# Kernel tuning notes

Measured on AMD Instinct MI355X. Metric: run time of the kernel, lower is better.

Reference implementation:

```python
"""One inference step (DEPTH layers) of a hybrid decoder with parallel gated token mixers.

Per layer (sandwich RMSNorm around every sub-layer, Conformer-style macaron FFNs):
  x = x + 0.5 * RMSNorm_post(SwiGLU_1(RMSNorm_pre(x)))
  h = RMSNorm(x); u = h @ W_in  (single combined projection, columns partitioned as
      [A_b | A_c | A_x | B_x | B_gate | gate_A | gate_B])
      branch A (short gated conv): yA = W_outA( A_b * dwconv3( A_c * A_x ) )
      branch B (Griffin recurrent block): yB = W_outB( gelu(B_gate) * RG-LRU( dwconv4(B_x) ) )
      m = (sigmoid(gate_A) * yA + sigmoid(gate_B) * yB) @ W_o
  x = x + RMSNorm_post(m)
  x = x + 0.5 * RMSNorm_post(SwiGLU_2(RMSNorm_pre(x)))
16 learned meta tokens are prepended to every prompt sequence and dropped from y_prompt.

Inputs:
  x_prompt      (BATCH, SEQ, D_MODEL)
  x_sample      (DEC_BATCH, DEC_SEQ, D_MODEL)
  state_conv_a  (DEPTH, DEC_BATCH, CONV_A_W-1, D_CONV)  last rows of A_c*A_x (conv-A input)
  state_conv_b  (DEPTH, DEC_BATCH, CONV_B_W-1, D_RNN)   last rows of B_x (conv-B input)
  state_rglru   (DEPTH, DEC_BATCH, D_RNN)               RG-LRU hidden state
  meta_tokens   (N_META, D_MODEL), then per-layer weights with leading DEPTH axis.
Output tuple:
  (y_prompt (BATCH, SEQ, D_MODEL),
   y_sample (DEC_BATCH, DEC_SEQ, D_MODEL),
   new_conv_a_prompt (DEPTH, BATCH, CONV_A_W-1, D_CONV),
   new_conv_b_prompt (DEPTH, BATCH, CONV_B_W-1, D_RNN),
   new_rglru_prompt  (DEPTH, BATCH, D_RNN),
   new_conv_a_sample (DEPTH, DEC_BATCH, CONV_A_W-1, D_CONV),
   new_conv_b_sample (DEPTH, DEC_BATCH, CONV_B_W-1, D_RNN),
   new_rglru_sample  (DEPTH, DEC_BATCH, D_RNN))
"""
import jax, jax.numpy as jnp
from jax import lax

D_MODEL = 1024
BATCH = 8
SEQ = 2048
DEPTH = 1
DEC_BATCH = 128
DEC_SEQ = 1

N_META = 16
D_CONV = D_MODEL
CONV_A_W = 3
D_RNN = D_MODEL
N_RNN_HEADS = 16
RNN_HEAD_DIM = D_RNN // N_RNN_HEADS
CONV_B_W = 4
RG_C = 8.0
D_FF = 2816
D_IN = 3 * D_CONV + 2 * D_RNN + 2 * D_MODEL
EPS = 1e-6


def _rmsnorm(x, g):
    xf = x.astype(jnp.float32)
    y = xf * lax.rsqrt(jnp.mean(xf * xf, axis=-1, keepdims=True) + EPS) * g.astype(jnp.float32)
    return y.astype(x.dtype)


def _swiglu(x, w_gate, w_up, w_down):
    return (jax.nn.silu(x @ w_gate) * (x @ w_up)) @ w_down


def _causal_dwconv(x, buf, w):
    T = x.shape[1]
    K = w.shape[0]
    xp = jnp.concatenate([buf.astype(x.dtype), x], axis=1)
    y = xp[:, 0:T] * w[0]
    for k in range(1, K):
        y = y + xp[:, k:k + T] * w[k]
    return y, xp[:, xp.shape[1] - (K - 1):]


def _rglru(x, h0, w_r, b_r, w_i, b_i, lam):
    Bsz, T, _ = x.shape
    xh = x.reshape(Bsz, T, N_RNN_HEADS, RNN_HEAD_DIM)
    r = jax.nn.sigmoid((jnp.einsum('bthi,hij->bthj', xh, w_r).reshape(Bsz, T, D_RNN) + b_r).astype(jnp.float32))
    i = jax.nn.sigmoid((jnp.einsum('bthi,hij->bthj', xh, w_i).reshape(Bsz, T, D_RNN) + b_i).astype(jnp.float32))
    log_a = -RG_C * r * jax.nn.softplus(-lam.astype(jnp.float32))
    a = jnp.exp(log_a)
    u = jnp.sqrt(-jnp.expm1(2.0 * log_a)) * (i * x.astype(jnp.float32))

    def step(h, au):
        a_t, u_t = au
        h = a_t * h + u_t
        return h, h

    h_last, hs = lax.scan(step, h0, (jnp.swapaxes(a, 0, 1), jnp.swapaxes(u, 0, 1)))
    return jnp.swapaxes(hs, 0, 1).astype(x.dtype), h_last


def _mixer(h, buf_a, buf_b, h0, p):
    u = h @ p['w_in']
    idx = [D_CONV, 2 * D_CONV, 3 * D_CONV, 3 * D_CONV + D_RNN,
           3 * D_CONV + 2 * D_RNN, 3 * D_CONV + 2 * D_RNN + D_MODEL]
    a_b, a_c, a_x, b_x, b_gate, g_a, g_b = jnp.split(u, idx, axis=-1)
    conv_a, new_buf_a = _causal_dwconv(a_c * a_x, buf_a, p['conv_a_w'])
    y_a = (a_b * conv_a) @ p['w_out_a']
    conv_b, new_buf_b = _causal_dwconv(b_x, buf_b, p['conv_b_w'])
    conv_b = conv_b + p['conv_b_b']
    rg, h_last = _rglru(conv_b, h0, p['w_rg_r'], p['b_rg_r'], p['w_rg_i'], p['b_rg_i'], p['rg_lambda'])
    y_b = (jax.nn.gelu(b_gate, approximate=True) * rg) @ p['w_out_b']
    merged = jax.nn.sigmoid(g_a) * y_a + jax.nn.sigmoid(g_b) * y_b
    return merged @ p['w_o'], new_buf_a, new_buf_b, h_last


def _layer(x, buf_a, buf_b, h0, p):
    x = x + 0.5 * _rmsnorm(_swiglu(_rmsnorm(x, p['g_ffn1_pre']), p['w_ffn1_gate'], p['w_ffn1_up'], p['w_ffn1_down']), p['g_ffn1_post'])
    m, nba, nbb, hl = _mixer(_rmsnorm(x, p['g_mix_pre']), buf_a, buf_b, h0, p)
    x = x + _rmsnorm(m, p['g_mix_post'])
    x = x + 0.5 * _rmsnorm(_swiglu(_rmsnorm(x, p['g_ffn2_pre']), p['w_ffn2_gate'], p['w_ffn2_up'], p['w_ffn2_down']), p['g_ffn2_post'])
    return x, nba, nbb, hl


def setup_inputs(seed: int = 0) -> dict:
    key = jax.random.key(seed)
    ks = iter(jax.random.split(key, 40))
    f32 = jnp.float32

    def nrm(shape, scale):
        return jax.random.normal(next(ks), shape, f32) * scale

    def gain(shape):
        return 1.0 + 0.05 * jax.random.normal(next(ks), shape, f32)

    L = DEPTH
    ac = jax.random.uniform(next(ks), (L, D_RNN), f32, 0.9, 0.999)
    a0 = ac ** (1.0 / RG_C)
    lam = jnp.log(a0) - jnp.log1p(-a0)
    return {
        'x_prompt': nrm((BATCH, SEQ, D_MODEL), 1.0),
        'x_sample': nrm((DEC_BATCH, DEC_SEQ, D_MODEL), 1.0),
        'state_conv_a': nrm((L, DEC_BATCH, CONV_A_W - 1, D_CONV), 1.0),
        'state_conv_b': nrm((L, DEC_BATCH, CONV_B_W - 1, D_RNN), 1.0),
        'state_rglru': nrm((L, DEC_BATCH, D_RNN), 0.5),
        'meta_tokens': nrm((N_META, D_MODEL), 1.0),
        'g_ffn1_pre': gain((L, D_MODEL)),
        'g_ffn1_post': gain((L, D_MODEL)),
        'w_ffn1_gate': nrm((L, D_MODEL, D_FF), D_MODEL ** -0.5),
        'w_ffn1_up': nrm((L, D_MODEL, D_FF), D_MODEL ** -0.5),
        'w_ffn1_down': nrm((L, D_FF, D_MODEL), D_FF ** -0.5),
        'g_mix_pre': gain((L, D_MODEL)),
        'g_mix_post': gain((L, D_MODEL)),
        'w_in': nrm((L, D_MODEL, D_IN), D_MODEL ** -0.5),
        'conv_a_w': nrm((L, CONV_A_W, D_CONV), CONV_A_W ** -0.5),
        'w_out_a': nrm((L, D_CONV, D_MODEL), D_CONV ** -0.5),
        'conv_b_w': nrm((L, CONV_B_W, D_RNN), CONV_B_W ** -0.5),
        'conv_b_b': nrm((L, D_RNN), 0.02),
        'w_rg_r': nrm((L, N_RNN_HEADS, RNN_HEAD_DIM, RNN_HEAD_DIM), RNN_HEAD_DIM ** -0.5),
        'b_rg_r': nrm((L, D_RNN), 0.02),
        'w_rg_i': nrm((L, N_RNN_HEADS, RNN_HEAD_DIM, RNN_HEAD_DIM), RNN_HEAD_DIM ** -0.5),
        'b_rg_i': nrm((L, D_RNN), 0.02),
        'rg_lambda': lam,
        'w_out_b': nrm((L, D_RNN, D_MODEL), D_RNN ** -0.5),
        'w_o': nrm((L, D_MODEL, D_MODEL), D_MODEL ** -0.5),
        'g_ffn2_pre': gain((L, D_MODEL)),
        'g_ffn2_post': gain((L, D_MODEL)),
        'w_ffn2_gate': nrm((L, D_MODEL, D_FF), D_MODEL ** -0.5),
        'w_ffn2_up': nrm((L, D_MODEL, D_FF), D_MODEL ** -0.5),
        'w_ffn2_down': nrm((L, D_FF, D_MODEL), D_FF ** -0.5),
    }


def reference(x_prompt, x_sample, state_conv_a, state_conv_b, state_rglru, meta_tokens,
              g_ffn1_pre, g_ffn1_post, w_ffn1_gate, w_ffn1_up, w_ffn1_down,
              g_mix_pre, g_mix_post, w_in, conv_a_w, w_out_a, conv_b_w, conv_b_b,
              w_rg_r, b_rg_r, w_rg_i, b_rg_i, rg_lambda, w_out_b, w_o,
              g_ffn2_pre, g_ffn2_post, w_ffn2_gate, w_ffn2_up, w_ffn2_down):
    Bp = x_prompt.shape[0]
    meta = jnp.broadcast_to(meta_tokens.astype(x_prompt.dtype)[None], (Bp, N_META, D_MODEL))
    xp = jnp.concatenate([meta, x_prompt], axis=1)
    xs = x_sample
    pa, pb, ph, sa, sb, sh = [], [], [], [], [], []
    for l in range(DEPTH):
        p = {
            'g_ffn1_pre': g_ffn1_pre[l], 'g_ffn1_post': g_ffn1_post[l],
            'w_ffn1_gate': w_ffn1_gate[l], 'w_ffn1_up': w_ffn1_up[l], 'w_ffn1_down': w_ffn1_down[l],
            'g_mix_pre': g_mix_pre[l], 'g_mix_post': g_mix_post[l], 'w_in': w_in[l],
            'conv_a_w': conv_a_w[l], 'w_out_a': w_out_a[l], 'conv_b_w': conv_b_w[l], 'conv_b_b': conv_b_b[l],
            'w_rg_r': w_rg_r[l], 'b_rg_r': b_rg_r[l], 'w_rg_i': w_rg_i[l], 'b_rg_i': b_rg_i[l],
            'rg_lambda': rg_lambda[l], 'w_out_b': w_out_b[l], 'w_o': w_o[l],
            'g_ffn2_pre': g_ffn2_pre[l], 'g_ffn2_post': g_ffn2_post[l],
            'w_ffn2_gate': w_ffn2_gate[l], 'w_ffn2_up': w_ffn2_up[l], 'w_ffn2_down': w_ffn2_down[l],
        }
        za = jnp.zeros((Bp, CONV_A_W - 1, D_CONV), xp.dtype)
        zb = jnp.zeros((Bp, CONV_B_W - 1, D_RNN), xp.dtype)
        zh = jnp.zeros((Bp, D_RNN), jnp.float32)
        xp, nba, nbb, nh = _layer(xp, za, zb, zh, p)
        pa.append(nba.astype(state_conv_a.dtype))
        pb.append(nbb.astype(state_conv_b.dtype))
        ph.append(nh.astype(state_rglru.dtype))
        xs, nba, nbb, nh = _layer(xs, state_conv_a[l], state_conv_b[l], state_rglru[l].astype(jnp.float32), p)
        sa.append(nba.astype(state_conv_a.dtype))
        sb.append(nbb.astype(state_conv_b.dtype))
        sh.append(nh.astype(state_rglru.dtype))
    y_prompt = xp[:, N_META:]
    y_sample = xs
    return (y_prompt, y_sample, jnp.stack(pa), jnp.stack(pb), jnp.stack(ph), jnp.stack(sa), jnp.stack(sb), jnp.stack(sh))
```

## Files before the change

### kernel.hip

```cpp
#include <hip/hip_runtime.h>
#include <hip/hip_cooperative_groups.h>
#include <cstdio>
namespace cg = cooperative_groups;

#ifndef REP_MASK
#define REP_MASK 0
#endif
#ifndef SINGLE_LAUNCH
#define SINGLE_LAUNCH 1
#endif

#define LAS __attribute__((address_space(3)))
typedef unsigned short bf16_t;
typedef short bf16x8 __attribute__((ext_vector_type(8)));
typedef float f32x4 __attribute__((ext_vector_type(4)));
typedef unsigned u32x4 __attribute__((ext_vector_type(4)));
typedef unsigned u32x2 __attribute__((ext_vector_type(2)));

constexpr int D = 1024, DFF = 2816, DIN = 7168;
constexpr int NB = 8, SEQ = 2048, NMETA = 16, TP = SEQ + NMETA;
constexpr int MP = NB * TP;
constexpr int NS = 128;
constexpr int M = MP + NS;
constexpr int CHUNK = 48, NCH = TP / CHUNK;
// ... 196 lines not shown
        } else {
            const int row0 = wr * 64 + fr; float* base = P + (size_t)(u.part * nz + u.z) * (BM * D);
#pragma unroll
            for (int ai = 0; ai < 2; ++ai)
#pragma unroll
                for (int m = 0; m < 4; ++m) { float* rowp = base + (size_t)(row0 + ai * HALF + m * 16) * D + col0;
#pragma unroll
                    for (int bj = 0; bj < 2; ++bj) { *(f32x4*)(rowp + bj * HALF) = acc[ai][bj][m][0]; *(f32x4*)(rowp + bj * HALF + 4) = acc[ai][bj][m][1]; } }
        }
    }
};
struct EpiGU {
    static constexpr bool PERM = true;
    bf16_t* O;
    __device__ __forceinline__ void operator()(const f32x4 (&acc)[2][2][4][2], const Unit& u, int wr, int wc, int fr, int fq) const {
        const int row0 = u.pm * BM + wr * 64 + fr, col0 = u.pn * HALF + wc * 32 + 8 * fq;
#pragma unroll
        for (int ai = 0; ai < 2; ++ai)
#pragma unroll
            for (int m = 0; m < 4; ++m) { bf16_t* rowp = O + (size_t)(row0 + ai * HALF + m * 16) * DFF + col0;
                float v[8];
#pragma unroll
                for (int n = 0; n < 2; ++n)
#pragma unroll
                    for (int j = 0; j < 4; ++j) { const float gt = acc[ai][0][m][n][j], up = acc[ai][1][m][n][j]; v[n * 4 + j] = gt * sigm(gt) * up; }
                u32x4 w; w.x = cvt_pk_bf16(v[0], v[1]); w.y = cvt_pk_bf16(v[2], v[3]); w.z = cvt_pk_bf16(v[4], v[5]); w.w = cvt_pk_bf16(v[6], v[7]);
                *(u32x4*)rowp = w; }
    }
};
struct EpiIN {
    static constexpr bool PERM = true;
    bf16_t* U;
    __device__ __forceinline__ void operator()(const f32x4 (&acc)[2][2][4][2], const Unit& u, int wr, int wc, int fr, int fq) const {
        const int row0 = u.pm * BM + wr * 64 + fr;
        if (u.pn >= 4 && u.pn < 12) {
            const int col0 = (u.pn - 4) * HALF + wc * 32 + 8 * fq; bf16_t* base = U + 2 * SLOT;
#pragma unroll
            for (int ai = 0; ai < 2; ++ai)
#pragma unroll
                for (int m = 0; m < 4; ++m) { bf16_t* rowp = base + (size_t)(row0 + ai * HALF + m * 16) * D + col0;
                    const f32x4 v0 = acc[ai][0][m][0] * acc[ai][1][m][0], v1 = acc[ai][0][m][1] * acc[ai][1][m][1];
                    u32x4 w; w.x = cvt_pk_bf16(v0[0], v0[1]); w.y = cvt_pk_bf16(v0[2], v0[3]); w.z = cvt_pk_bf16(v1[0], v1[1]); w.w = cvt_pk_bf16(v1[2], v1[3]);
                    *(u32x4*)rowp = w; }
        } else {
            int slot, ct; if (u.pn < 4) { slot = 0; ct = u.pn; } else { const int sg = (u.pn - 12) >> 2; slot = sg == 0 ? 3 : (sg == 1 ? 1 : sg + 2); ct = (u.pn - 12) & 3; }
            const int col0 = ct * BM + wc * 32 + 8 * fq; bf16_t* base = U + (size_t)slot * SLOT;
#pragma unroll
            for (int ai = 0; ai < 2; ++ai)
#pragma unroll
                for (int m = 0; m < 4; ++m) { bf16_t* rowp = base + (size_t)(row0 + ai * HALF + m * 16) * D + col0;
#pragma unroll
                    for (int bj = 0; bj < 2; ++bj) { const f32x4 v0 = acc[ai][bj][m][0], v1 = acc[ai][bj][m][1];
                        u32x4 w; w.x = cvt_pk_bf16(v0[0], v0[1]); w.y = cvt_pk_bf16(v0[2], v0[3]); w.z = cvt_pk_bf16(v1[0], v1[1]); w.w = cvt_pk_bf16(v1[2], v1[3]);
                        *(u32x4*)(rowp + bj * HALF) = w; } }
        }
    }
};
}

__device__ __forceinline__ int conv_map(int mode, int n) {
    if (mode == 0) return n;
    if (mode == 1) return 256 * (n >> 7) + (n & 127);
    if (mode == 2) return 256 * (n >> 7) + 128 + (n & 127);
    const int seg = n >> 10, j = n & 1023;
    if (seg == 0) return j;
    if (seg == 1) return 1024 + 256 * (j >> 7) + (j & 127);
    if (seg == 2) return 1024 + 256 * (j >> 7) + 128 + (j & 127);
    return 3072 + (seg - 3) * 1024 + j;
}
__device__ __forceinline__ void conv_tile(const float* __restrict__ src, int K, int N, bf16_t* __restrict__ dst, int mode, int tile, LAS float* sl, int tid) {
    const int ntn = N >> 6; const int tk = tile / ntn, tn = tile - tk * ntn; const int k0 = tk * 64, n0 = tn * 64;
#pragma unroll
    for (int q = 0; q < 2; ++q) { const int kr = (tid >> 4) + 32 * q; const f32x4 v = *(const f32x4*)(src + (size_t)(k0 + kr) * N + n0 + (tid & 15) * 4);
        LAS float* d = sl + kr * 65 + (tid & 15) * 4; d[0] = v[0]; d[1] = v[1]; d[2] = v[2]; d[3] = v[3]; }
    __syncthreads();
    const int n = tid >> 3, ko = (tid & 7) * 8;
    float f[8];
#pragma unroll
    for (int i = 0; i < 8; ++i) f[i] = sl[(ko + i) * 65 + n];
    u32x4 w; w.x = cvt_pk_bf16(f[0], f[1]); w.y = cvt_pk_bf16(f[2], f[3]); w.z = cvt_pk_bf16(f[4], f[5]); w.w = cvt_pk_bf16(f[6], f[7]);
    *(u32x4*)(dst + (size_t)conv_map(mode, n0 + n) * K + k0 + ko) = w;
    __syncthreads();
}
template <int II, int K, int N, int MODE>
__device__ __forceinline__ void conv_mat(const Params& p, size_t dst, LAS unsigned char* lds, int tid) {
    constexpr int ntiles = (K >> 6) * (N >> 6);
    for (int t = blockIdx.x; t < ntiles; t += gridDim.x) conv_tile(p.in[II], K, N, (bf16_t*)(p.ws + dst), MODE, t, (LAS float*)lds, tid);
}
__device__ __forceinline__ void convert_set0(const Params& p, LAS unsigned char* lds, int tid) {
    conv_mat<8, 1024, 2816, 1>(p, WS_WGU, lds, tid);
    conv_mat<9, 1024, 2816, 2>(p, WS_WGU, lds, tid);
    conv_mat<10, 2816, 1024, 0>(p, WS_WD, lds, tid);
    conv_mat<13, 1024, 7168, 3>(p, WS_WIN, lds, tid);
    conv_mat<15, 1024, 1024, 0>(p, WS_WOAB, lds, tid);
    conv_mat<23, 1024, 1024, 0>(p, WS_WOAB + (size_t)1024 * 1024 * 2, lds, tid);
    conv_mat<24, 1024, 1024, 0>(p, WS_WO, lds, tid);
}
__device__ __forceinline__ void convert_set1(const Params& p, LAS unsigned char* lds, int tid) {
    conv_mat<27, 1024, 2816, 1>(p, WS_WGU, lds, tid);
    conv_mat<28, 1024, 2816, 2>(p, WS_WGU, lds, tid);
    conv_mat<29, 2816, 1024, 0>(p, WS_WD, lds, tid);
}

__device__ __forceinline__ void norm_phase(const Params& p, int mode, int tid, bool dry, int nsplit) {
    const int lane = tid & 63, gw = blockIdx.x * 8 + (tid >> 6), nw = gridDim.x * 8;
    const float* gpost = mode == 1 ? p.in[7] : (mode == 2 ? p.in[12] : p.in[26]);
    const float* gpre = mode == 0 ? p.in[6] : (mode == 1 ? p.in[11] : p.in[25]);
    const float cc = mode == 2 ? 1.0f : 0.5f;
    const bf16_t* Yb = (const bf16_t*)(p.ws + WS_Y); const float* PY = (const float*)(p.ws + WS_PY); bf16_t* H = (bf16_t*)(p.ws + WS_H);
    for (int r = gw; r < M; r += nw) {
        const float* xin = mode <= 1 ? x0row(p, r) : xrow(p, r);
        f32x4 xv[4];
#pragma unroll
        for (int q = 0; q < 4; ++q) xv[q] = *(const f32x4*)(xin + lane * 4 + 256 * q);
        if (mode > 0) {
            f32x4 yv[4]; float ss = 0.f;
            if (r < MAINR) {
#pragma unroll
                for (int q = 0; q < 4; ++q) { const u32x2 w = *(const u32x2*)(Yb + (size_t)r * D + lane * 4 + 256 * q); yv[q] = (f32x4){bflo(w.x), bfhi(w.x), bflo(w.y), bfhi(w.y)}; }
            } else {
#pragma unroll
                for (int q = 0; q < 4; ++q) yv[q] = (f32x4){0.f, 0.f, 0.f, 0.f};
                for (int ks = 0; ks < nsplit; ++ks) {
#pragma unroll
                    for (int q = 0; q < 4; ++q) yv[q] += *(const f32x4*)(PY + ((size_t)ks * 256 + (r - MAINR)) * D + lane * 4 + 256 * q);
                }
            }
#pragma unroll
            for (int q = 0; q < 4; ++q) ss += yv[q][0] * yv[q][0] + yv[q][1] * yv[q][1] + yv[q][2] * yv[q][2] + yv[q][3] * yv[q][3];
            ss = wave_sum(ss, lane);
            const float rs = cc * rsqrtf(ss * (1.0f / D) + EPS);
#pragma unroll
            for (int q = 0; q < 4; ++q) xv[q] += yv[q] * rs * *(const f32x4*)(gpost + lane * 4 + 256 * q);
            float* xo = xrow(p, r);
            if (!dry) {
#pragma unroll
                for (int q = 0; q < 4; ++q) *(f32x4*)(xo + lane * 4 + 256 * q) = xv[q];
            }
        }
        if (mode < 3) {
            float ss = 0.f;
#pragma unroll
            for (int q = 0; q < 4; ++q) ss += xv[q][0] * xv[q][0] + xv[q][1] * xv[q][1] + xv[q][2] * xv[q][2] + xv[q][3] * xv[q][3];
            ss = wave_sum(ss, lane);
            const float rs = rsqrtf(ss * (1.0f / D) + EPS);
#pragma unroll
            for (int q = 0; q < 4; ++q) { const f32x4 hv = xv[q] * rs * *(const f32x4*)(gpre + lane * 4 + 256 * q); u32x2 w; w.x = cvt_pk_bf16(hv[0], hv[1]); w.y = cvt_pk_bf16(hv[2], hv[3]);
                *(u32x2*)(H + (size_t)r * D + lane * 4 + 256 * q) = w; }
        }
    }
}

constexpr int WL_BYTES = 11264;
template <bool FINAL>
__device__ __forceinline__ void scan_item(const Params& p, int b, int j, int h, LAS unsigned char* wl, const LAS unsigned char* wlds, int lane, bool dry) {
    bf16_t* U = (bf16_t*)(p.ws + WS_U);
    const bf16_t* bx = U + 3 * SLOT; bf16_t* bg = U + 1 * SLOT; bf16_t* bgo = dry ? (bf16_t*)(p.ws + WS_H) : bg;
    float* summ = (float*)(p.ws + WS_SUMM);
    const int c = h * 64 + lane, fr = lane & 15, fq = lane >> 4;
    const size_t row0 = (size_t)b * TP + (size_t)j * CHUNK;
    const LAS unsigned char* wq = wlds + fr * 144 + fq * 16;
    float brv[4], biv[4], lcv[4];
#pragma unroll
    for (int nt = 0; nt < 4; ++nt) { const int ch = h * 64 + nt * 16 + fr; brv[nt] = p.in[19][ch]; biv[nt] = p.in[21][ch]; lcv[nt] = -8.0f * log1pf(expf(-p.in[22][ch])); }
    const float w0 = p.in[16][c], w1 = p.in[16][D + c], w2 = p.in[16][2 * D + c], w3 = p.in[16][3 * D + c], cbias = p.in[17][c];
    float xm3 = 0.f, xm2 = 0.f, xm1 = 0.f;
    if (j > 0) { xm3 = bf2f(bx[(row0 - 3) * D + c]); xm2 = bf2f(bx[(row0 - 2) * D + c]); xm1 = bf2f(bx[(row0 - 1) * D + c]); }
    float hh = 0.f, ap = 1.f;
    if (FINAL) {
        const float* sp = summ + ((size_t)b * NCH * D + c) * 2;
        for (int i0 = 0; i0 < j; i0 += 16) {
            float va[16], vh[16];
#pragma unroll
            for (int k = 0; k < 16; ++k) { if (i0 + k < j) { const float2 v = *(const float2*)(sp + (size_t)(i0 + k) * D * 2); va[k] = v.x; vh[k] = v.y; } else { va[k] = 1.f; vh[k] = 0.f; } }
#pragma unroll
            for (int k = 0; k < 16; ++k) hh = va[k] * hh + vh[k];
        }
    }
    LAS unsigned short* cbT = (LAS unsigned short*)wl;
    LAS float* xu = (LAS float*)(wl + 2304);
    LAS float* aS = (LAS float*)(wl + 2304 + 4352);
    bf16_t xr[16], gr[16], xn[16];
#pragma unroll
    for (int tt = 0; tt < 16; ++tt) xr[tt] = bx[(row0 + tt) * D + c];
#pragma unroll
    for (int g = 0; g < 3; ++g) {
        const size_t r0 = row0 + (size_t)g * 16;
        if (FINAL) {
#pragma unroll
            for (int tt = 0; tt < 16; ++tt) gr[tt] = bg[(r0 + tt) * D + c];
        }
        if (g < 2) {
#pragma unroll
            for (int tt = 0; tt < 16; ++tt) xn[tt] = bx[(r0 + 16 + tt) * D + c];
        }
#pragma unroll
        for (int tt = 0; tt < 16; ++tt) { const float x = bf2f(xr[tt]); const float cb = w0 * xm3 + w1 * xm2 + w2 * xm1 + w3 * x + cbias; xm3 = xm2; xm2 = xm1; xm1 = x;
            cbT[tt * 72 + lane] = f2bf(cb); xu[tt * 68 + lane] = cb; }
        __builtin_amdgcn_wave_barrier();
        const bf16x8 a0 = *(const LAS bf16x8*)(cbT + fr * 72 + fq * 8), a1 = *(const LAS bf16x8*)(cbT + fr * 72 + 32 + fq * 8);
        f32x4 accR[4], accI[4];
#pragma unroll
        for (int nt = 0; nt < 4; ++nt) {
            const bf16x8 r0w = *(const LAS bf16x8*)(wq + nt * 2304), r1w = *(const LAS bf16x8*)(wq + nt * 2304 + 64);
            const bf16x8 i0w = *(const LAS bf16x8*)(wq + 9216 + nt * 2304), i1w = *(const LAS bf16x8*)(wq + 9216 + nt * 2304 + 64);
            accR[nt] = __builtin_amdgcn_mfma_f32_16x16x32_bf16(a0, r0w, (f32x4){0.f, 0.f, 0.f, 0.f}, 0, 0, 0);
            accR[nt] = __builtin_amdgcn_mfma_f32_16x16x32_bf16(a1, r1w, accR[nt], 0, 0, 0);
            accI[nt] = __builtin_amdgcn_mfma_f32_16x16x32_bf16(a0, i0w, (f32x4){0.f, 0.f, 0.f, 0.f}, 0, 0, 0);
            accI[nt] = __builtin_amdgcn_mfma_f32_16x16x32_bf16(a1, i1w, accI[nt], 0, 0, 0);
        }
#pragma unroll
        for (int nt = 0; nt < 4; ++nt)
#pragma unroll
            for (int i = 0; i < 4; ++i) { const int idx = (fq * 4 + i) * 68 + nt * 16 + fr; const float x = xu[idx];
                const float r = sigm(accR[nt][i] + brv[nt]), ig = sigm(accI[nt][i] + biv[nt]);
                const float la = lcv[nt] * r; const float a = __expf(la);
                const float z2 = 2.0f * la;
                const float m2s = -z2 * (1.0f + z2 * (0.5f + z2 * (0.16666667f + z2 * (0.041666668f + z2 * (0.0083333338f + z2 * 0.0013888889f)))));
                const float m2 = z2 > -0.25f ? m2s : 1.0f - a * a;
                xu[idx] = __builtin_amdgcn_sqrtf(m2) * ig * x; aS[idx] = a; }
        __builtin_amdgcn_wave_barrier();
#pragma unroll
        for (int tt = 0; tt < 16; ++tt) { const float a = aS[tt * 68 + lane], uu = xu[tt * 68 + lane]; hh = a * hh + uu;
            if (!FINAL) ap *= a; else bgo[(r0 + tt) * D + c] = f2bf(gelu_tanh(bf2f(gr[tt])) * hh); }
        __builtin_amdgcn_wave_barrier();
        if (g < 2) {
#pragma unroll
            for (int tt = 0; tt < 16; ++tt) xr[tt] = xn[tt];
        }
    }
    if (!FINAL) { *(float2*)(summ + (((size_t)b * NCH + j) * D + c) * 2) = make_float2(ap, hh); }
    else if (j == NCH - 1) { p.out[O_RGP + (size_t)b * D + c] = hh; p.out[O_CBP + ((size_t)b * 3 + 0) * D + c] = xm3; p.out[O_CBP + ((size_t)b * 3 + 1) * D + c] = xm2; p.out[O_CBP + ((size_t)b * 3 + 2) * D + c] = xm1; }
}
template <bool FINAL>
__device__ __forceinline__ void scan_phase(const Params& p, LAS unsigned char* lds, int tid, bool dry) {
    const int wid = tid >> 6, lane = tid & 63;
    LAS unsigned char* wl = lds + wid * WL_BYTES;
    LAS unsigned char* wlds = lds + 8 * WL_BYTES;
    const int h = blockIdx.x & 15;
    {
        const bf16_t* wt = (const bf16_t*)(p.ws + WS_WRG);
#pragma unroll
        for (int q = 0; q < 2; ++q) { const int e = tid + q * 512, g = e >> 9, jrow = (e >> 3) & 63, pc = e & 7;
            *(LAS u32x4*)(wlds + g * 9216 + jrow * 144 + pc * 16) = *(const u32x4*)(wt + (size_t)g * 65536 + (size_t)(h * 64 + jrow) * 64 + pc * 8); }
    }
    __syncthreads();
    const int nbh = gridDim.x >> 4;
    for (int it = (blockIdx.x >> 4) * 8 + wid; it < NB * NCH; it += nbh * 8) scan_item<FINAL>(p, it / NCH, it % NCH, h, wl, wlds, lane, dry);
    __syncthreads();
}
__device__ __forceinline__ void za_phase(const Params& p, int tid, bool dry) {
    bf16_t* U = (bf16_t*)(p.ws + WS_U); bf16_t* ab = U; bf16_t* abo = dry ? (bf16_t*)(p.ws + WS_H) : ab; const bf16_t* ca = U + 2 * SLOT;
    const float* cw = p.in[14];
    for (int idx = blockIdx.x * 512 + tid; idx < NB * 129 * 128; idx += gridDim.x * 512) {
        const int vc = idx & 127, tb = (idx >> 7) % 129, b = idx / (128 * 129); const int c0 = vc * 8;
        float w[3][8];
#pragma unroll
        for (int k = 0; k < 3; ++k) { const f32x4 a = *(const f32x4*)(cw + k * D + c0), bq = *(const f32x4*)(cw + k * D + c0 + 4);
#pragma unroll
            for (int e = 0; e < 4; ++e) { w[k][e] = a[e]; w[k][4 + e] = bq[e]; } }
        const size_t r0 = (size_t)b * TP + (size_t)tb * 16;
        float p2[8], p1[8];
        if (tb > 0) { const u32x4 q2 = *(const u32x4*)(ca + (r0 - 2) * D + c0), q1 = *(const u32x4*)(ca + (r0 - 1) * D + c0);
#pragma unroll
            for (int e = 0; e < 4; ++e) { p2[2 * e] = bflo(q2[e]); p2[2 * e + 1] = bfhi(q2[e]); p1[2 * e] = bflo(q1[e]); p1[2 * e + 1] = bfhi(q1[e]); } }
        else {
#pragma unroll
            for (int e = 0; e < 8; ++e) { p2[e] = 0.f; p1[e] = 0.f; } }
#pragma unroll 4
        for (int tt = 0; tt < 16; ++tt) {
            const u32x4 qc = *(const u32x4*)(ca + (r0 + tt) * D + c0), qa = *(const u32x4*)(ab + (r0 + tt) * D + c0);
            float cv[8], av[8], zv[8];
#pragma unroll
            for (int e = 0; e < 4; ++e) { cv[2 * e] = bflo(qc[e]); cv[2 * e + 1] = bfhi(qc[e]); av[2 * e] = bflo(qa[e]); av[2 * e + 1] = bfhi(qa[e]); }
#pragma unroll
            for (int e = 0; e < 8; ++e) { zv[e] = av[e] * (w[0][e] * p2[e] + w[1][e] * p1[e] + w[2][e] * cv[e]); p2[e] = p1[e]; p1[e] = cv[e]; }
            u32x4 o; o.x = cvt_pk_bf16(zv[0], zv[1]); o.y = cvt_pk_bf16(zv[2], zv[3]); o.z = cvt_pk_bf16(zv[4], zv[5]); o.w = cvt_pk_bf16(zv[6], zv[7]);
            *(u32x4*)(abo + (r0 + tt) * D + c0) = o;
        }
        if (tb == 128) {
            float* o2 = p.out + O_CAP + ((size_t)b * 2 + 0) * D + c0; float* o1 = p.out + O_CAP + ((size_t)b * 2 + 1) * D + c0;
            *(f32x4*)o2 = (f32x4){p2[0], p2[1], p2[2], p2[3]}; *(f32x4*)(o2 + 4) = (f32x4){p2[4], p2[5], p2[6], p2[7]};
            *(f32x4*)o1 = (f32x4){p1[0], p1[1], p1[2], p1[3]}; *(f32x4*)(o1 + 4) = (f32x4){p1[4], p1[5], p1[6], p1[7]};
        }
    }
}
__device__ __forceinline__ void sample_phase(const Params& p, LAS unsigned char* lds, int tid) {
    bf16_t* U = (bf16_t*)(p.ws + WS_U);
    LAS float* cbs = (LAS float*)lds;
    for (int it = blockIdx.x; it < NS / 4; it += gridDim.x) {
        for (int e = tid; e < 4 * D; e += 512) {
            const int s = it * 4 + (e >> 10), c = e & 1023; const size_t ro = (size_t)(MP + s) * D + c;
            const float cav = bf2f(U[2 * SLOT + ro]), abv = bf2f(U[ro]);
            const float s0 = p.in[2][((size_t)s * 2 + 0) * D + c], s1 = p.in[2][((size_t)s * 2 + 1) * D + c];
            const float cva = p.in[14][c] * s0 + p.in[14][D + c] * s1 + p.in[14][2 * D + c] * cav;
            U[ro] = f2bf(abv * cva);
            p.out[O_CAS + ((size_t)s * 2 + 0) * D + c] = s1; p.out[O_CAS + ((size_t)s * 2 + 1) * D + c] = cav;
            const float bxv = bf2f(U[3 * SLOT + ro]);
            const float t0 = p.in[3][((size_t)s * 3 + 0) * D + c], t1 = p.in[3][((size_t)s * 3 + 1) * D + c], t2 = p.in[3][((size_t)s * 3 + 2) * D + c];
            const float cb = p.in[16][c] * t0 + p.in[16][D + c] * t1 + p.in[16][2 * D + c] * t2 + p.in[16][3 * D + c] * bxv + p.in[17][c];
            p.out[O_CBS + ((size_t)s * 3 + 0) * D + c] = t1; p.out[O_CBS + ((size_t)s * 3 + 1) * D + c] = t2; p.out[O_CBS + ((size_t)s * 3 + 2) * D + c] = bxv;
            cbs[e] = cb;
        }
        __syncthreads();
#pragma unroll 1
        for (int cq = 0; cq < 2; ++cq) {
            const int c = tid + cq * 512, h = c >> 6, jj = c & 63;
            float ar[4] = {0.f, 0.f, 0.f, 0.f}, ai[4] = {0.f, 0.f, 0.f, 0.f};
            const float* wr_ = p.in[18] + (size_t)h * 4096 + jj; const float* wi_ = p.in[20] + (size_t)h * 4096 + jj;
#pragma unroll 8
            for (int i = 0; i < 64; ++i) { const float wrv = wr_[i * 64], wiv = wi_[i * 64];
#pragma unroll
                for (int s = 0; s < 4; ++s) { const float x = cbs[s * D + h * 64 + i]; ar[s] += x * wrv; ai[s] += x * wiv; } }
            const float lc = -8.0f * log1pf(expf(-p.in[22][c])), brc = p.in[19][c], bic = p.in[21][c];
#pragma unroll
            for (int s = 0; s < 4; ++s) { const int sg = it * 4 + s; const size_t ro = (size_t)(MP + sg) * D + c;
                const float r = sigm(ar[s] + brc), ig = sigm(ai[s] + bic); const float la = lc * r; const float a = expf(la); const float mult = sqrtf(-expm1f(2.0f * la));
                const float hn = a * p.in[4][(size_t)sg * D + c] + mult * ig * cbs[s * D + c];
                p.out[O_RGS + (size_t)sg * D + c] = hn;
                U[1 * SLOT + ro] = f2bf(gelu_tanh(bf2f(U[1 * SLOT + ro])) * hn); }
        }
        __syncthreads();
    }
}

__device__ __forceinline__ void merge_phase(const Params& p, int tid) {
    const bf16_t* U = (const bf16_t*)(p.ws + WS_U); bf16_t* H = (bf16_t*)(p.ws + WS_H); const float* PO = (const float*)(p.ws + WS_POAB);
    for (size_t i = (size_t)blockIdx.x * 512 + tid; i < SLOT / 8; i += (size_t)gridDim.x * 512) {
        const u32x4 ga = *(const u32x4*)(U + 4 * SLOT + i * 8), gb = *(const u32x4*)(U + 5 * SLOT + i * 8);
        float ya[8], yb[8];
        const int row = (int)(i >> 7);
        if (row < MAINR) {
            const u32x4 a = *(const u32x4*)(U + 2 * SLOT + i * 8), b = *(const u32x4*)(U + 3 * SLOT + i * 8);
#pragma unroll
            for (int e = 0; e < 4; ++e) { ya[2 * e] = bflo(a[e]); ya[2 * e + 1] = bfhi(a[e]); yb[2 * e] = bflo(b[e]); yb[2 * e + 1] = bfhi(b[e]); }
        } else {
            const size_t o = (size_t)(row - MAINR) * D + (size_t)(i & 127) * 8;
#pragma unroll
            for (int e = 0; e < 8; ++e) { ya[e] = 0.f; yb[e] = 0.f; }
#pragma unroll
            for (int ks = 0; ks < 4; ++ks) {
                const f32x4 a0 = *(const f32x4*)(PO + (size_t)(ks * 2 + 0) * (256 * D) + o), a1 = *(const f32x4*)(PO + (size_t)(ks * 2 + 0) * (256 * D) + o + 4);
                const f32x4 b0 = *(const f32x4*)(PO + (size_t)(ks * 2 + 1) * (256 * D) + o), b1 = *(const f32x4*)(PO + (size_t)(ks * 2 + 1) * (256 * D) + o + 4);
#pragma unroll
                for (int e = 0; e < 4; ++e) { ya[e] += a0[e]; ya[4 + e] += a1[e]; yb[e] += b0[e]; yb[4 + e] += b1[e]; }
            }
        }
        u32x4 o4;
#pragma unroll
        for (int e = 0; e < 4; ++e) { const float lo = sigm(bflo(ga[e])) * ya[2 * e] + sigm(bflo(gb[e])) * yb[2 * e], hi = sigm(bfhi(ga[e])) * ya[2 * e + 1] + sigm(bfhi(gb[e])) * yb[2 * e + 1]; o4[e] = cvt_pk_bf16(lo, hi); }
        *(u32x4*)(H + i * 8) = o4;
    }
}

#define XB_TMO      128
#define XB_XCNT(j)  (256  + 64 * (j))
#define XB_XSUB(j)  (1280 + 64 * (j))
#define XB_XGEN(j)  (2304 + 64 * (j))
#define XB_TOP      3328
#define XB_TOPGEN   3392
#define XCD_BAR_WORDS 3456
#define XB_SPIN_CAP (1u << 18)
__device__ __forceinline__ unsigned xb_ld(unsigned* p)              { return __hip_atomic_load(p, __ATOMIC_RELAXED, __HIP_MEMORY_SCOPE_AGENT); }
__device__ __forceinline__ unsigned xb_add(unsigned* p, unsigned v) { return __hip_atomic_fetch_add(p, v, __ATOMIC_RELAXED, __HIP_MEMORY_SCOPE_AGENT); }
__device__ __forceinline__ unsigned xb_xcc_id() { return (unsigned)__builtin_amdgcn_s_getreg((3 << 11) | 20) & 0xFu; }
#define XB_SPIN(cond, bar) do { unsigned _sp = 0; while (cond) { __builtin_amdgcn_s_sleep(1); \
    if ((++_sp & 255u) == 0u) { if (xb_ld(&(bar)[XB_TMO])) break; if (_sp > XB_SPIN_CAP) { atomicAdd(&(bar)[XB_TMO], 1u); break; } } } } while (0)
struct XcdBarrier { unsigned* bar; unsigned x; volatile LAS unsigned* st; };
__device__ __forceinline__ XcdBarrier xcd_barrier_post(unsigned* bar, volatile LAS unsigned* st) {
    XcdBarrier b; b.bar = bar; b.x = xb_xcc_id(); b.st = st;
    if (threadIdx.x == 0) (void)xb_add(&bar[XB_XCNT(b.x)], 1u);
    return b;
}
__device__ __forceinline__ void xcd_barrier_complete(unsigned* bar, unsigned x, unsigned& nloc, unsigned& nx) {
    const unsigned G = gridDim.x * gridDim.y * gridDim.z;
    unsigned sum, cnt, mine, sp = 0u;
    for (;;) {
        sum = 0u; cnt = 0u; mine = 0u;
#pragma unroll
        for (unsigned j = 0; j < 16; ++j) { const unsigned c = xb_ld(&bar[XB_XCNT(j)]); sum += c; cnt += (c > 0u) ? 1u : 0u; mine = (j == x) ? c : mine; }
        if (sum == G) break;
        __builtin_amdgcn_s_sleep(1);
        if ((++sp & 255u) == 0u) { if (xb_ld(&bar[XB_TMO])) break; if (sp > XB_SPIN_CAP) { atomicAdd(&bar[XB_TMO], 1u); break; } }
    }
    nloc = mine > 0u ? mine : 1u; nx = cnt > 0u ? cnt : 1u;
}
__device__ __forceinline__ void xcd_barrier(const XcdBarrier& b) {
    asm volatile("s_waitcnt vmcnt(0)" ::: "memory");
    __syncthreads();
    if (threadIdx.x == 0) {
        unsigned* bar = b.bar;
        __builtin_amdgcn_s_waitcnt(0);
        unsigned nloc = b.st[0], nx = b.st[1];
        if (nloc == 0u) { xcd_barrier_complete(bar, b.x, nloc, nx); b.st[0] = nloc; b.st[1] = nx; }
        const unsigned old = xb_add(&bar[XB_XSUB(b.x)], 1u);
        const unsigned gen = old / nloc;
        if (old + 1u == (gen + 1u) * nloc) {
            __builtin_amdgcn_fence(__ATOMIC_RELEASE, "agent");
            asm volatile("s_waitcnt vmcnt(0)" ::: "memory");
            const unsigned og = xb_add(&bar[XB_TOP], 1u);
            const unsigned tg = og / nx;
            if (og + 1u == (tg + 1u) * nx) xb_add(&bar[XB_TOPGEN], 1u);
            else XB_SPIN(xb_ld(&bar[XB_TOPGEN]) == tg, bar);
            __builtin_amdgcn_fence(__ATOMIC_ACQUIRE, "agent");
            xb_add(&bar[XB_XGEN(b.x)], 1u);
            asm volatile("s_waitcnt vmcnt(0)" ::: "memory");
        } else {
            XB_SPIN(xb_ld(&bar[XB_XGEN(b.x)]) == gen, bar);
            __builtin_amdgcn_fence(__ATOMIC_ACQUIRE, "agent");
            asm volatile("s_waitcnt vmcnt(0)" ::: "memory");
        }
    }
    __syncthreads();
}

constexpr int NPHASE = 14;
constexpr int LDS_BYTES = 131072 + 16;
__global__ void __launch_bounds__(512, 2) mk_fwd(Params p, int ph_lo, int ph_hi) {
    extern __shared__ __attribute__((aligned(16))) unsigned char shm[];
    LAS unsigned char* lds = (LAS unsigned char*)shm;
    cg::grid_group grid = cg::this_grid();
    if (threadIdx.x == 0) { *(LAS u32x4*)(lds + 131072) = (u32x4){0u, 0u, 0u, 0u}; }
    __syncthreads();
    const XcdBarrier xb = xcd_barrier_post((unsigned*)(p.ws + WS_BAR), (volatile LAS unsigned*)(lds + 131072));
    bool first_sync = true;
    for (int ph2 = ph_lo * 2; ph2 < ph_hi * 2; ++ph2) {
        const int ph = ph2 >> 1; const bool dry = !(ph2 & 1);
        if (dry && !((REP_MASK >> ph) & 1)) continue;
        int tid = threadIdx.x; asm volatile("" : "+v"(tid));
        if (ph == 0) {
            convert_set0(p, lds, tid);
            bf16_t* wt = (bf16_t*)(p.ws + WS_WRG);
            for (int o = blockIdx.x * 512 + tid; o < 2 * 65536; o += gridDim.x * 512) { const int g = o >> 16, h = (o >> 12) & 15, j = (o >> 6) & 63, i = o & 63;
                wt[o] = f2bf((g ? p.in[20] : p.in[18])[(size_t)(h * 64 + i) * 64 + j]); }
            norm_phase(p, 0, tid, dry, 0);
        } else if (ph == 1 || ph == 11) {
            pg8::Gemm g{(const bf16_t*)(p.ws + WS_H), (const bf16_t*)(p.ws + WS_WGU), M, 2 * DFF, D, 0, 0};
            pg8::StaticOrder S; S.init(M, 2 * DFF, D, gridDim.x, blockIdx.x);
            pg8::EpiGU E{(bf16_t*)(p.ws + WS_ACT)};
            pg8::gemm_phase(lds, g, S, E);
        } else if (ph == 2 || ph == 12 || ph == 9 || ph == 7) {
            const bool dn = (ph == 2 || ph == 12), oab = (ph == 7);
            pg8::Gemm g{(const bf16_t*)(p.ws + (dn ? WS_ACT : (oab ? WS_U : WS_H))), (const bf16_t*)(p.ws + (dn ? WS_WD : (oab ? WS_WOAB : WS_WO))), M, D, dn ? DFF : D, SB, (size_t)1024 * 1024 * 2};
            pg8::SplitOrder S; S.init(oab ? 2 * D : D, dn ? DFF : D, gridDim.x, blockIdx.x, dn ? 11 : 4, 4);
            pg8::EpiBF E{(bf16_t*)(p.ws + (oab ? WS_U + 2 * SB : WS_Y)), SLOT, (float*)(p.ws + (oab ? WS_POAB : WS_PY)), oab ? 2 : 1};
            pg8::gemm_phase(lds, g, S, E);
        } else if (ph == 3) {
            norm_phase(p, 1, tid, dry, 11);
        } else if (ph == 4) {
            pg8::Gemm g{(const bf16_t*)(p.ws + WS_H), (const bf16_t*)(p.ws + WS_WIN), M, DIN, D, 0, 0};
            pg8::StaticOrder S; S.init(M, DIN, D, gridDim.x, blockIdx.x);
            pg8::EpiIN E{(bf16_t*)(p.ws + WS_U)};
            pg8::gemm_phase(lds, g, S, E);
        } else if (ph == 5) {
            scan_phase<false>(p, lds, tid, dry);
            za_phase(p, tid, dry);
        } else if (ph == 6) {
            if (!dry) sample_phase(p, lds, tid);
            scan_phase<true>(p, lds, tid, dry);
        } else if (ph == 8) {
            merge_phase(p, tid);
        } else if (ph == 10) {
            convert_set1(p, lds, tid);
            norm_phase(p, 2, tid, dry, 4);
        } else if (ph == 13) {
            norm_phase(p, 3, tid, dry, 11);
        }
        if (ph2 + 1 < ph_hi * 2) { if (first_sync) { grid.sync(); first_sync = false; } else xcd_barrier(xb); }
    }
}

extern "C" void kernel_launch(void* const* d_in, const int* in_sizes, int n_in, void* d_out, int out_size, void* d_ws, size_t ws_size, hipStream_t stream) {
    if (n_in != 30 || ws_size < WS_END) { fprintf(stderr, "kernel_launch: unexpected n_in %d / ws_size %zu (need %zu)\n", n_in, ws_size, (size_t)WS_END); return; }
    Params p{};
    for (int i = 0; i < 30; ++i) p.in[i] = (const float*)d_in[i];
    p.out = (float*)d_out; p.ws = (unsigned char*)d_ws;
    (void)hipFuncSetAttribute((const void*)mk_fwd, hipFuncAttributeMaxDynamicSharedMemorySize, LDS_BYTES);
    static int grid_blocks = 0;
    if (!grid_blocks) {
        int dev = 0, cus = 0, per_cu = 0;
        (void)hipGetDevice(&dev);
        (void)hipDeviceGetAttribute(&cus, hipDeviceAttributeMultiprocessorCount, dev);
        (void)hipOccupancyMaxActiveBlocksPerMultiprocessor(&per_cu, (const void*)mk_fwd, 512, LDS_BYTES);
        if (per_cu < 1) { fprintf(stderr, "kernel_launch: occupancy query says %d blocks/CU\n", per_cu); per_cu = 1; }
        grid_blocks = cus;
    }
    (void)hipMemsetAsync((unsigned char*)d_ws + WS_BAR, 0, 16384, stream);
#if SINGLE_LAUNCH
    int lo = 0, hi = NPHASE;
    void* args[] = {&p, &lo, &hi};
    hipError_t e = hipLaunchCooperativeKernel((const void*)mk_fwd, dim3(grid_blocks), dim3(512), args, LDS_BYTES, stream);
    if (e != hipSuccess) fprintf(stderr, "cooperative launch failed: %s (grid %d)\n", hipGetErrorString(e), grid_blocks);
#else
    for (int ph = 0; ph < NPHASE; ++ph) hipLaunchKernelGGL(mk_fwd, dim3(grid_blocks), dim3(512), LDS_BYTES, stream, p, ph, ph + 1);
#endif
}
```

Baseline: 1.416 ms.

## Replace two-pass RG-LRU chunk scan with single scan plus linear carry fixup

The chunked RG-LRU scan used to run twice: a first pass that produced per-chunk summaries, then a final pass that recomputed conv, gates and MFMA for every chunk. Now one pass writes the output assuming a zero carry-in, along with gelu(gate)*cumulative-decay into the H buffer. A new fix phase then adds the carry term (prefix of the chunk summaries times that stored product) to each row. The conv-A phase moves into phase 6 to balance the load, and sample_phase iterates in reverse block order with more unrolling. The catch is extra bf16 traffic for the pp buffer and the read-modify-write pass, plus added bf16 rounding error, since output and product are each rounded before being combined.

```diff
diff --git a/kernel.hip b/kernel.hip
--- a/kernel.hip
+++ b/kernel.hip
@@ -372,10 +372,9 @@
 }
 
 constexpr int WL_BYTES = 11264;
-template <bool FINAL>
 __device__ __forceinline__ void scan_item(const Params& p, int b, int j, int h, LAS unsigned char* wl, const LAS unsigned char* wlds, int lane, bool dry) {
     bf16_t* U = (bf16_t*)(p.ws + WS_U);
-    const bf16_t* bx = U + 3 * SLOT; bf16_t* bg = U + 1 * SLOT; bf16_t* bgo = dry ? (bf16_t*)(p.ws + WS_H) : bg;
+    const bf16_t* bx = U + 3 * SLOT; bf16_t* bg = U + 1 * SLOT; bf16_t* pp = (bf16_t*)(p.ws + WS_H);
     float* summ = (float*)(p.ws + WS_SUMM);
     const int c = h * 64 + lane, fr = lane & 15, fq = lane >> 4;
     const size_t row0 = (size_t)b * TP + (size_t)j * CHUNK;
@@ -387,16 +386,6 @@
     float xm3 = 0.f, xm2 = 0.f, xm1 = 0.f;
     if (j > 0) { xm3 = bf2f(bx[(row0 - 3) * D + c]); xm2 = bf2f(bx[(row0 - 2) * D + c]); xm1 = bf2f(bx[(row0 - 1) * D + c]); }
     float hh = 0.f, ap = 1.f;
-    if (FINAL) {
-        const float* sp = summ + ((size_t)b * NCH * D + c) * 2;
-        for (int i0 = 0; i0 < j; i0 += 16) {
-            float va[16], vh[16];
-#pragma unroll
-            for (int k = 0; k < 16; ++k) { if (i0 + k < j) { const float2 v = *(const float2*)(sp + (size_t)(i0 + k) * D * 2); va[k] = v.x; vh[k] = v.y; } else { va[k] = 1.f; vh[k] = 0.f; } }
-#pragma unroll
-            for (int k = 0; k < 16; ++k) hh = va[k] * hh + vh[k];
-        }
-    }
     LAS unsigned short* cbT = (LAS unsigned short*)wl;
     LAS float* xu = (LAS float*)(wl + 2304);
     LAS float* aS = (LAS float*)(wl + 2304 + 4352);
@@ -406,10 +395,8 @@
 #pragma unroll
     for (int g = 0; g < 3; ++g) {
         const size_t r0 = row0 + (size_t)g * 16;
-        if (FINAL) {
-#pragma unroll
-            for (int tt = 0; tt < 16; ++tt) gr[tt] = bg[(r0 + tt) * D + c];
-        }
+#pragma unroll
+        for (int tt = 0; tt < 16; ++tt) gr[tt] = bg[(r0 + tt) * D + c];
         if (g < 2) {
 #pragma unroll
             for (int tt = 0; tt < 16; ++tt) xn[tt] = bx[(r0 + 16 + tt) * D + c];
@@ -441,18 +428,19 @@
                 xu[idx] = __builtin_amdgcn_sqrtf(m2) * ig * x; aS[idx] = a; }
         __builtin_amdgcn_wave_barrier();
 #pragma unroll
-        for (int tt = 0; tt < 16; ++tt) { const float a = aS[tt * 68 + lane], uu = xu[tt * 68 + lane]; hh = a * hh + uu;
-            if (!FINAL) ap *= a; else bgo[(r0 + tt) * D + c] = f2bf(gelu_tanh(bf2f(gr[tt])) * hh); }
+        for (int tt = 0; tt < 16; ++tt) { const float a = aS[tt * 68 + lane], uu = xu[tt * 68 + lane]; hh = a * hh + uu; ap *= a;
+            const float gl = gelu_tanh(bf2f(gr[tt]));
+            if (!dry) bg[(r0 + tt) * D + c] = f2bf(gl * hh);
+            pp[(r0 + tt) * D + c] = f2bf(gl * ap); }
         __builtin_amdgcn_wave_barrier();
         if (g < 2) {
 #pragma unroll
             for (int tt = 0; tt < 16; ++tt) xr[tt] = xn[tt];
         }
     }
-    if (!FINAL) { *(float2*)(summ + (((size_t)b * NCH + j) * D + c) * 2) = make_float2(ap, hh); }
-    else if (j == NCH - 1) { p.out[O_RGP + (size_t)b * D + c] = hh; p.out[O_CBP + ((size_t)b * 3 + 0) * D + c] = xm3; p.out[O_CBP + ((size_t)b * 3 + 1) * D + c] = xm2; p.out[O_CBP + ((size_t)b * 3 + 2) * D + c] = xm1; }
-}
-template <bool FINAL>
+    *(float2*)(summ + (((size_t)b * NCH + j) * D + c) * 2) = make_float2(ap, hh);
+    if (j == NCH - 1) { p.out[O_CBP + ((size_t)b * 3 + 0) * D + c] = xm3; p.out[O_CBP + ((size_t)b * 3 + 1) * D + c] = xm2; p.out[O_CBP + ((size_t)b * 3 + 2) * D + c] = xm1; }
+}
 __device__ __forceinline__ void scan_phase(const Params& p, LAS unsigned char* lds, int tid, bool dry) {
     const int wid = tid >> 6, lane = tid & 63;
     LAS unsigned char* wl = lds + wid * WL_BYTES;
@@ -466,11 +454,45 @@
     }
     __syncthreads();
     const int nbh = gridDim.x >> 4;
-    for (int it = (blockIdx.x >> 4) * 8 + wid; it < NB * NCH; it += nbh * 8) scan_item<FINAL>(p, it / NCH, it % NCH, h, wl, wlds, lane, dry);
+    for (int it = (blockIdx.x >> 4) * 8 + wid; it < NB * NCH; it += nbh * 8) scan_item(p, it / NCH, it % NCH, h, wl, wlds, lane, dry);
     __syncthreads();
 }
+__device__ __forceinline__ void fix_phase(const Params& p, LAS unsigned char* lds, int tid, bool dry) {
+    bf16_t* zb = (bf16_t*)(p.ws + WS_U) + 1 * SLOT; const bf16_t* pp = (const bf16_t*)(p.ws + WS_H);
+    const float* summ = (const float*)(p.ws + WS_SUMM);
+    LAS float* cs = (LAS float*)lds;
+    for (int it = blockIdx.x; it < NB * (NCH - 1); it += gridDim.x) {
+        const int b = it / (NCH - 1), j = it % (NCH - 1) + 1;
+#pragma unroll
+        for (int cq = 0; cq < 2; ++cq) {
+            const int c = tid + cq * 512; const float* sp = summ + ((size_t)b * NCH * D + c) * 2; float hh = 0.f;
+            for (int i0 = 0; i0 < j; i0 += 16) {
+                float va[16], vh[16];
+#pragma unroll
+                for (int k = 0; k < 16; ++k) { if (i0 + k < j) { const float2 v = *(const float2*)(sp + (size_t)(i0 + k) * D * 2); va[k] = v.x; vh[k] = v.y; } else { va[k] = 1.f; vh[k] = 0.f; } }
+#pragma unroll
+                for (int k = 0; k < 16; ++k) hh = va[k] * hh + vh[k];
+            }
+            cs[c] = hh;
+            if (j == NCH - 1) { const float2 v = *(const float2*)(sp + (size_t)j * D * 2); p.out[O_RGP + (size_t)b * D + c] = v.x * hh + v.y; }
+        }
+        __syncthreads();
+        const size_t row0 = (size_t)b * TP + (size_t)j * CHUNK;
+#pragma unroll 4
+        for (int q = 0; q < CHUNK * 128 / 512; ++q) {
+            const int e = tid + q * 512, tt = e >> 7, vc = e & 127; const size_t o = (row0 + tt) * D + vc * 8;
+            const u32x4 zq = *(const u32x4*)(zb + o), pq = *(const u32x4*)(pp + o);
+            const f32x4 c0 = *(const LAS f32x4*)(cs + vc * 8), c1 = *(const LAS f32x4*)(cs + vc * 8 + 4);
+            u32x4 w;
+            w.x = cvt_pk_bf16(bflo(zq.x) + bflo(pq.x) * c0[0], bfhi(zq.x) + bfhi(pq.x) * c0[1]); w.y = cvt_pk_bf16(bflo(zq.y) + bflo(pq.y) * c0[2], bfhi(zq.y) + bfhi(pq.y) * c0[3]);
+            w.z = cvt_pk_bf16(bflo(zq.z) + bflo(pq.z) * c1[0], bfhi(zq.z) + bfhi(pq.z) * c1[1]); w.w = cvt_pk_bf16(bflo(zq.w) + bflo(pq.w) * c1[2], bfhi(zq.w) + bfhi(pq.w) * c1[3]);
+            if (!dry) *(u32x4*)(zb + o) = w;
+        }
+        __syncthreads();
+    }
+}
 __device__ __forceinline__ void za_phase(const Params& p, int tid, bool dry) {
-    bf16_t* U = (bf16_t*)(p.ws + WS_U); bf16_t* ab = U; bf16_t* abo = dry ? (bf16_t*)(p.ws + WS_H) : ab; const bf16_t* ca = U + 2 * SLOT;
+    bf16_t* U = (bf16_t*)(p.ws + WS_U); bf16_t* ab = U; const bf16_t* ca = U + 2 * SLOT;
     const float* cw = p.in[14];
     for (int idx = blockIdx.x * 512 + tid; idx < NB * 129 * 128; idx += gridDim.x * 512) {
         const int vc = idx & 127, tb = (idx >> 7) % 129, b = idx / (128 * 129); const int c0 = vc * 8;
@@ -496,7 +518,7 @@
 #pragma unroll
             for (int e = 0; e < 8; ++e) { zv[e] = av[e] * (w[0][e] * p2[e] + w[1][e] * p1[e] + w[2][e] * cv[e]); p2[e] = p1[e]; p1[e] = cv[e]; }
             u32x4 o; o.x = cvt_pk_bf16(zv[0], zv[1]); o.y = cvt_pk_bf16(zv[2], zv[3]); o.z = cvt_pk_bf16(zv[4], zv[5]); o.w = cvt_pk_bf16(zv[6], zv[7]);
-            *(u32x4*)(abo + (r0 + tt) * D + c0) = o;
+            if (!dry) *(u32x4*)(ab + (r0 + tt) * D + c0) = o;
         }
         if (tb == 128) {
             float* o2 = p.out + O_CAP + ((size_t)b * 2 + 0) * D + c0; float* o1 = p.out + O_CAP + ((size_t)b * 2 + 1) * D + c0;
@@ -508,7 +530,8 @@
 __device__ __forceinline__ void sample_phase(const Params& p, LAS unsigned char* lds, int tid) {
     bf16_t* U = (bf16_t*)(p.ws + WS_U);
     LAS float* cbs = (LAS float*)lds;
-    for (int it = blockIdx.x; it < NS / 4; it += gridDim.x) {
+    for (int it = gridDim.x - 1 - blockIdx.x; it < NS / 4; it += gridDim.x) {
+#pragma unroll 2
         for (int e = tid; e < 4 * D; e += 512) {
             const int s = it * 4 + (e >> 10), c = e & 1023; const size_t ro = (size_t)(MP + s) * D + c;
             const float cav = bf2f(U[2 * SLOT + ro]), abv = bf2f(U[ro]);
@@ -528,7 +551,7 @@
             const int c = tid + cq * 512, h = c >> 6, jj = c & 63;
             float ar[4] = {0.f, 0.f, 0.f, 0.f}, ai[4] = {0.f, 0.f, 0.f, 0.f};
             const float* wr_ = p.in[18] + (size_t)h * 4096 + jj; const float* wi_ = p.in[20] + (size_t)h * 4096 + jj;
-#pragma unroll 8
+#pragma unroll 16
             for (int i = 0; i < 64; ++i) { const float wrv = wr_[i * 64], wiv = wi_[i * 64];
 #pragma unroll
                 for (int s = 0; s < 4; ++s) { const float x = cbs[s * D + h * 64 + i]; ar[s] += x * wrv; ai[s] += x * wiv; } }
@@ -673,11 +696,11 @@
             pg8::EpiIN E{(bf16_t*)(p.ws + WS_U)};
             pg8::gemm_phase(lds, g, S, E);
         } else if (ph == 5) {
-            scan_phase<false>(p, lds, tid, dry);
-            za_phase(p, tid, dry);
+            scan_phase(p, lds, tid, dry);
         } else if (ph == 6) {
             if (!dry) sample_phase(p, lds, tid);
-            scan_phase<true>(p, lds, tid, dry);
+            fix_phase(p, lds, tid, dry);
+            za_phase(p, tid, dry);
         } else if (ph == 8) {
             merge_phase(p, tid);
         } else if (ph == 10) {
```

Result: faster. 1.384 ms (-2.2%).
